# Performance work log

Measured on AMD Instinct MI355X. Metric: run time of the kernel, lower is better.

Reference implementation:

```python
"""Hybrid decoder layer: conditioned macaron SwiGLU FFNs around a parallel-branch token mixer.

One layer (DEPTH layers in general), all mixers causal:
  h = x + 0.5 * gate1(c) * SwiGLU_1(adaLN_1(RMSNorm(x), c))
  u = adaLN_2(RMSNorm(h), c)
  [q_sb,k_sb,v_sb | q_dn,k_dn,v_dn,z_dn,b_dn,a_dn | r_sb,r_dn] = u @ W_in   (one combined projection)
  y_sb = Up_sb(StickBreakingAttention(QKNorm(q_sb), QKNorm(k_sb), v_sb))   (8 heads x 64)
  y_dn = Up_dn(GatedDeltaNet(conv+silu(q,k,v), beta, decay, out-gate z))     (4 heads x 128)
  h = h + gate2(c) * W_out(sigmoid(r_sb) * y_sb + sigmoid(r_dn) * y_dn)
  out = h + 0.5 * gate3(c) * SwiGLU_2(adaLN_3(RMSNorm(h), c))
Inputs: x (BATCH, SEQ, D_MODEL), c (BATCH, D_MODEL), per-layer weights stacked on a leading DEPTH axis.
Output: (BATCH, SEQ, D_MODEL).
"""
import jax, jax.numpy as jnp
from jax import lax
import numpy as np

D_MODEL = 1024
BATCH = 8
SEQ = 2048
DEPTH = 1

SB_HEADS = 8
SB_HEAD_DIM = 64
SB_BLOCK = 128
DN_HEADS = 4
DN_KEY_DIM = 128
DN_VALUE_DIM = 128
DN_CONV = 4
DN_CHUNK = 64
D_FF = 2816
N_MOD = 9
EPS = 1e-6

SB_W = SB_HEADS * SB_HEAD_DIM
DN_QK_W = DN_HEADS * DN_KEY_DIM
DN_V_W = DN_HEADS * DN_VALUE_DIM
IN_SPLITS = (SB_W, SB_W, SB_W, DN_QK_W, DN_QK_W, DN_V_W, DN_V_W, DN_HEADS, DN_HEADS, D_MODEL, D_MODEL)
IN_WIDTH = 3 * SB_W + 2 * DN_QK_W + 2 * DN_V_W + 2 * DN_HEADS + 2 * D_MODEL


def rms_norm(x, gain):
    xf = x.astype(jnp.float32)
    y = xf * lax.rsqrt(jnp.mean(xf * xf, axis=-1, keepdims=True) + EPS)
    return (y * gain.astype(jnp.float32)).astype(x.dtype)


def l2_norm(x):
    xf = x.astype(jnp.float32)
    return xf * lax.rsqrt(jnp.sum(xf * xf, axis=-1, keepdims=True) + EPS)


def modulate(x, shift, scale):
    return x * (1.0 + scale) + shift


def swiglu(u, w_in, w_out):
    a, b = jnp.split(u @ w_in, 2, axis=-1)
    return (jax.nn.silu(a) * b) @ w_out


def causal_depthwise_conv(x, w):
    k = w.shape[0]
    return lax.conv_general_dilated(
        x, w[:, None, :].astype(x.dtype), window_strides=(1,), padding=[(k - 1, 0)],
        dimension_numbers=("NWC", "WIO", "NWC"), feature_group_count=x.shape[-1])


def stick_breaking_attention(q, k, v):
    seq = q.shape[2]
    scale = SB_HEAD_DIM ** -0.5
    outs = []
    for blk in range(seq // SB_BLOCK):
        start = blk * SB_BLOCK
        end = start + SB_BLOCK
        qb = q[:, :, start:end]
        kb = k[:, :, :end]
        vb = v[:, :, :end]
        z = jnp.einsum("bhqd,bhkd->bhqk", qb, kb, preferred_element_type=jnp.float32) * scale
        t_pos = start + jnp.arange(SB_BLOCK)[:, None]
        s_pos = jnp.arange(end)[None, :]
        causal = s_pos < t_pos
        log_beta = jax.nn.log_sigmoid(z)
        log_keep = jnp.where(causal, jax.nn.log_sigmoid(-z), 0.0)
        later = lax.cumsum(log_keep, axis=3, reverse=True) - log_keep
        w = jnp.where(causal, jnp.exp(log_beta + later), 0.0)
        outs.append(jnp.einsum("bhqk,bhkd->bhqd", w.astype(v.dtype), vb))
    return jnp.concatenate(outs, axis=2)


def gated_delta_rule_chunked(q, k, v, g, beta):
    bsz, seq, nh, dk = q.shape
    dv = v.shape[-1]
    c = DN_CHUNK
    n = seq // c
    f32 = jnp.float32
    q = q.astype(f32) * (dk ** -0.5)
    chunk = lambda a: a.astype(f32).transpose(0, 2, 1, 3).reshape(bsz, nh, n, c, a.shape[-1])
    q, k, v = chunk(q), chunk(k), chunk(v)
    g = jnp.cumsum(g.astype(f32).transpose(0, 2, 1).reshape(bsz, nh, n, c), axis=-1)
    beta = beta.astype(f32).transpose(0, 2, 1).reshape(bsz, nh, n, c)
    kb = k * beta[..., None]
    vb = v * beta[..., None]
    incl = jnp.tril(jnp.ones((c, c), dtype=bool))
    strict = jnp.tril(jnp.ones((c, c), dtype=bool), -1)
    diff = g[..., :, None] - g[..., None, :]
    decay = jnp.where(incl, jnp.exp(jnp.where(incl, diff, 0.0)), 0.0)
    lower = jnp.where(strict, jnp.einsum("bhnid,bhnjd->bhnij", kb, k) * decay, 0.0)
    rhs = jnp.concatenate([vb, kb * jnp.exp(g)[..., None]], axis=-1)
    sol = lax.linalg.triangular_solve(lower, rhs, left_side=True, lower=True, unit_diagonal=True)
    u, w = sol[..., :dv], sol[..., dv:]
    a_qk = jnp.where(incl, jnp.einsum("bhnid,bhnjd->bhnij", q, k) * decay, 0.0)

    def step(state, inp):
        q_c, k_c, u_c, w_c, g_c, a_c = inp
        v_new = u_c - jnp.matmul(w_c, state)
        o = jnp.matmul(q_c * jnp.exp(g_c)[..., None], state) + jnp.matmul(a_c, v_new)
        g_last = g_c[..., -1]
        k_dec = k_c * jnp.exp(g_last[..., None] - g_c)[..., None]
        state = state * jnp.exp(g_last)[..., None, None] + jnp.einsum("bhcd,bhce->bhde", k_dec, v_new)
        return state, o

    xs = tuple(jnp.moveaxis(a, 2, 0) for a in (q, k, u, w, g, a_qk))
    state0 = jnp.zeros((bsz, nh, dk, dv), f32)
    _, o = lax.scan(step, state0, xs)
    o = jnp.moveaxis(o, 0, 2).reshape(bsz, nh, seq, dv)
    return o.transpose(0, 2, 1, 3)


def hybrid_mixer(u, w_in, g_q_sb, g_k_sb, w_conv, a_log, dt_bias, g_dn_out, w_up_sb, w_up_dn, w_out):
    bsz, seq, _ = u.shape
    offsets = [int(o) for o in np.cumsum(IN_SPLITS)[:-1]]
    (q_sb, k_sb, v_sb, q_dn, k_dn, v_dn, z_dn, b_dn, a_dn, r_sb, r_dn) = jnp.split(u @ w_in, offsets, axis=-1)

    to_heads = lambda t: t.reshape(bsz, seq, SB_HEADS, SB_HEAD_DIM)
    q_a = rms_norm(to_heads(q_sb), g_q_sb).transpose(0, 2, 1, 3)
    k_a = rms_norm(to_heads(k_sb), g_k_sb).transpose(0, 2, 1, 3)
    v_a = to_heads(v_sb).transpose(0, 2, 1, 3)
    y_sb = stick_breaking_attention(q_a, k_a, v_a)
    y_sb = y_sb.transpose(0, 2, 1, 3).reshape(bsz, seq, SB_W) @ w_up_sb

    qkv = jax.nn.silu(causal_depthwise_conv(jnp.concatenate([q_dn, k_dn, v_dn], axis=-1), w_conv))
    q_b, k_b, v_b = jnp.split(qkv, [DN_QK_W, 2 * DN_QK_W], axis=-1)
    q_b = l2_norm(q_b.reshape(bsz, seq, DN_HEADS, DN_KEY_DIM))
    k_b = l2_norm(k_b.reshape(bsz, seq, DN_HEADS, DN_KEY_DIM))
    v_b = v_b.reshape(bsz, seq, DN_HEADS, DN_VALUE_DIM)
    beta = jax.nn.sigmoid(b_dn.astype(jnp.float32))
    g = -jnp.exp(a_log.astype(jnp.float32)) * jax.nn.softplus(a_dn.astype(jnp.float32) + dt_bias.astype(jnp.float32))
    o = gated_delta_rule_chunked(q_b, k_b, v_b, g, beta)
    o = rms_norm(o, g_dn_out) * jax.nn.silu(z_dn.reshape(bsz, seq, DN_HEADS, DN_VALUE_DIM).astype(jnp.float32))
    y_dn = o.reshape(bsz, seq, DN_V_W).astype(u.dtype) @ w_up_dn

    merged = jax.nn.sigmoid(r_sb) * y_sb + jax.nn.sigmoid(r_dn) * y_dn
    return merged @ w_out


def setup_inputs(seed: int = 0) -> dict:
    key = jax.random.key(seed)
    ks = jax.random.split(key, 24)
    nrm = lambda k, shape, fan_in: jax.random.normal(k, shape, jnp.float32) * (fan_in ** -0.5)
    gain = lambda k, shape: 1.0 + 0.02 * jax.random.normal(k, shape, jnp.float32)
    dt = jnp.exp(jax.random.uniform(ks[14], (DEPTH, DN_HEADS), jnp.float32, np.log(1e-3), np.log(1e-1)))
    return {
        "x": jax.random.normal(ks[0], (BATCH, SEQ, D_MODEL), jnp.float32),
        "c": jax.random.normal(ks[1], (BATCH, D_MODEL), jnp.float32),
        "w_ada": nrm(ks[2], (DEPTH, D_MODEL, N_MOD * D_MODEL), D_MODEL),
        "b_ada": 0.02 * jax.random.normal(ks[3], (DEPTH, N_MOD * D_MODEL), jnp.float32),
        "g_ffn1": gain(ks[4], (DEPTH, D_MODEL)),
        "w_ffn1_in": nrm(ks[5], (DEPTH, D_MODEL, 2 * D_FF), D_MODEL),
        "w_ffn1_out": nrm(ks[6], (DEPTH, D_FF, D_MODEL), D_FF),
        "g_mix": gain(ks[7], (DEPTH, D_MODEL)),
        "w_in": nrm(ks[8], (DEPTH, D_MODEL, IN_WIDTH), D_MODEL),
        "g_q_sb": gain(ks[9], (DEPTH, SB_HEAD_DIM)),
        "g_k_sb": gain(ks[10], (DEPTH, SB_HEAD_DIM)),
        "w_conv": nrm(ks[11], (DEPTH, DN_CONV, 2 * DN_QK_W + DN_V_W), DN_CONV),
        "a_log": jnp.log(jax.random.uniform(ks[12], (DEPTH, DN_HEADS), jnp.float32, 1.0, 16.0)),
        "dt_bias": dt + jnp.log(-jnp.expm1(-dt)),
        "g_dn_out": gain(ks[13], (DEPTH, DN_VALUE_DIM)),
        "w_up_sb": nrm(ks[15], (DEPTH, SB_W, D_MODEL), SB_W),
        "w_up_dn": nrm(ks[16], (DEPTH, DN_V_W, D_MODEL), DN_V_W),
        "w_out": nrm(ks[17], (DEPTH, D_MODEL, D_MODEL), D_MODEL),
        "g_ffn2": gain(ks[18], (DEPTH, D_MODEL)),
        "w_ffn2_in": nrm(ks[19], (DEPTH, D_MODEL, 2 * D_FF), D_MODEL),
        "w_ffn2_out": nrm(ks[20], (DEPTH, D_FF, D_MODEL), D_FF),
    }


def reference(x, c, w_ada, b_ada, g_ffn1, w_ffn1_in, w_ffn1_out, g_mix, w_in, g_q_sb, g_k_sb, w_conv,
              a_log, dt_bias, g_dn_out, w_up_sb, w_up_dn, w_out, g_ffn2, w_ffn2_in, w_ffn2_out):
    h = x
    cond = jax.nn.silu(c)
    for l in range(DEPTH):
        mod = cond @ w_ada[l] + b_ada[l]
        sh1, sc1, gt1, sh2, sc2, gt2, sh3, sc3, gt3 = [m[:, None, :] for m in jnp.split(mod, N_MOD, axis=-1)]
        u = modulate(rms_norm(h, g_ffn1[l]), sh1, sc1)
        h = h + 0.5 * gt1 * swiglu(u, w_ffn1_in[l], w_ffn1_out[l])
        u = modulate(rms_norm(h, g_mix[l]), sh2, sc2)
        h = h + gt2 * hybrid_mixer(u, w_in[l], g_q_sb[l], g_k_sb[l], w_conv[l], a_log[l], dt_bias[l],
                                   g_dn_out[l], w_up_sb[l], w_up_dn[l], w_out[l])
        u = modulate(rms_norm(h, g_ffn2[l]), sh3, sc3)
        h = h + 0.5 * gt3 * swiglu(u, w_ffn2_in[l], w_ffn2_out[l])
    return h.astype(x.dtype)
```

## Files before the change

### kernel.hip

```cpp
#include <hip/hip_runtime.h>
#include <hip/hip_cooperative_groups.h>
#include <cstdio>
namespace cg = cooperative_groups;

#define LAS __attribute__((address_space(3)))
typedef unsigned short bf16_t;
typedef short bf16x8 __attribute__((ext_vector_type(8)));
typedef float f32x4 __attribute__((ext_vector_type(4)));
typedef unsigned u32x4 __attribute__((ext_vector_type(4)));
typedef unsigned u32x2 __attribute__((ext_vector_type(2)));
typedef float f32x16 __attribute__((ext_vector_type(16)));
typedef float f32x2 __attribute__((ext_vector_type(2)));
typedef __bf16 nbf16x2 __attribute__((ext_vector_type(2)));

constexpr int T = 16384, D = 1024, SEQ = 2048, NB = 8, FF = 2816, NIN = 5632, INW = 5640, NMOD = 9216;
constexpr int C_QSB = 0, C_KSB = 512, C_VSB = 1024, C_QDN = 1536, C_KDN = 2048, C_VDN = 2560, C_ZDN = 3072, C_RSB = 3584, C_RDN = 4608;
constexpr float EPS = 1e-6f;
constexpr int LDS_BYTES = 131072 + 64;
constexpr size_t MiB = 1024 * 1024;
constexpr size_t WS_MOD = 0, WS_BG = 512 * 1024, WS_SS = 242 * MiB, WS_W = 2 * MiB;
constexpr size_t W_FFIN = WS_W, W_FFOUT = W_FFIN + (size_t)2 * FF * D * 2, W_IN = W_FFOUT + (size_t)D * FF * 2, W_UPSB = W_IN + (size_t)NIN * D * 2,
                 W_UPDN = W_UPSB + (size_t)D * 512 * 2, W_OUT = W_UPDN + (size_t)D * 512 * 2, W_END = W_OUT + (size_t)D * D * 2;
constexpr size_t WS_U = 34 * MiB, WS_P = 66 * MiB;
static_assert(W_END <= WS_U, "weights overflow");
constexpr size_t WS_EGL = 384 * 1024, WS_CTR = 400 * 1024, WS_BAR = 416 * 1024;
constexpr size_t WS_VT = W_FFIN;
static_assert((size_t)T * 512 * 2 <= W_IN - W_FFIN, "Vt overflow");

enum { I_X = 0, I_C, I_WADA, I_BADA, I_GFFN1, I_WFFN1IN, I_WFFN1OUT, I_GMIX, I_WIN, I_GQSB, I_GKSB, I_WCONV, I_ALOG, I_DTBIAS, I_GDNOUT, I_WUPSB, I_WUPDN, I_WOUT, I_GFFN2, I_WFFN2IN, I_WFFN2OUT, N_IN };
struct Params { const float* in[N_IN]; float* out; unsigned char* ws; };

__device__ __forceinline__ float bf_lo(unsigned w) { return __uint_as_float(w << 16); }
__device__ __forceinline__ float bf_hi(unsigned w) { return __uint_as_float(w & 0xffff0000u); }
__device__ __forceinline__ float bf2f(bf16_t b) { return __uint_as_float(((unsigned)b) << 16); }
__device__ __forceinline__ unsigned pk2(float lo, float hi) { unsigned r; asm("v_cvt_pk_bf16_f32 %0, %1, %2" : "=v"(r) : "v"(lo), "v"(hi)); return r; }
__device__ __forceinline__ unsigned cpk2(float lo, float hi) { const f32x2 v = {lo, hi}; return __builtin_bit_cast(unsigned, __builtin_convertvector(v, nbf16x2)); }
__device__ __forceinline__ bf16_t f2bf(float f) { return (bf16_t)(pk2(f, 0.f) & 0xffffu); }
__device__ __forceinline__ float fexp(float x) { return __builtin_amdgcn_exp2f(x * 1.4426950408889634f); }
__device__ __forceinline__ float flog(float x) { return __builtin_amdgcn_logf(x) * 0.6931471805599453f; }
__device__ __forceinline__ float fsigmoid(float x) { return __builtin_amdgcn_rcpf(1.f + fexp(-x)); }
__device__ __forceinline__ float fsilu(float x) { return x * fsigmoid(x); }
__device__ __forceinline__ float fsoftplus(float x) { return fmaxf(x, 0.f) + flog(1.f + fexp(-fabsf(x))); }
__device__ __forceinline__ float wave_sum(float v) {
#pragma unroll
    for (int o = 1; o < 64; o <<= 1) v += __shfl_xor(v, o);
    return v;
}
#define LDS_WAIT() asm volatile("s_waitcnt lgkmcnt(0)" ::: "memory")

namespace pg8 {
constexpr int BM = 256, BK = 64, HALF = 128, HTB = HALF * BK * 2, STAGE_BYTES = 8 * HTB, NXCD = 8, WGM = 8;
__host__ __device__ __forceinline__ int lds_byte(int r, int c) { const int st = (r >> 4) * 2 + (c >> 5), rr = r & 15, cc = c & 31, ob = rr * 64 + cc * 2; return st * 1024 + (ob ^ (((ob >> 9) & 1) << 5)); }
__host__ __device__ __forceinline__ void stage_rc(int b, int& R, int& C) { const int st = b / 1024, sb = b % 1024, swz = sb ^ (((sb >> 9) & 1) << 5); R = (st >> 1) * 16 + swz / 64; C = (st & 1) * 32 + (swz % 64) / 2; }
__host__ __device__ __forceinline__ int perm32(int rho) { const int n = rho >> 4, i = rho & 15; return 8 * (i >> 2) + 4 * n + (i & 3); }
struct Unit { int pm, pn; };
struct Gemm { const bf16_t* A; const bf16_t* Bt; int M, N, K, lda; };
struct StaticOrder {
    int nM, nN, nwg, G, c;
    __host__ __device__ void init(int M, int N, int G_, int c_) { nM = M / BM; nN = N / BM; nwg = nM * nN; G = G_; c = c_; }
    __host__ __device__ bool next(int i, Unit& u) const {
        const long L = (long)i * G + c; if (L >= nwg) return false;
        int wgid = (int)L; { const int q = nwg / NXCD, r = nwg % NXCD, xcd = wgid % NXCD, off = wgid / NXCD; wgid = (xcd < r ? xcd * (q + 1) : r * (q + 1) + (xcd - r) * q) + off; }
        const int nig = WGM * nN, gid = wgid / nig, fm = gid * WGM, gsz = (nM - fm) < WGM ? (nM - fm) : WGM;
        u.pm = fm + ((wgid % nig) % gsz); u.pn = (wgid % nig) / gsz; return true;
    }
};
template <class Epi>
__device__ __forceinline__ void gemm_phase(LAS unsigned char* lds, const Gemm g, const StaticOrder& S, const Epi& E) {
    int tid = threadIdx.x; asm volatile("" : "+v"(tid));
    const int wid = __builtin_amdgcn_readfirstlane(tid >> 6), lane = tid & 63, wr = wid >> 2, wc = wid & 3, fr = lane & 15, fq = lane >> 4;
    const int K = g.K, nt = K / BK, lda = g.lda;
    unsigned voffA[2], voffB[2];
#pragma unroll
    for (int i = 0; i < 2; ++i) { int R, C; stage_rc(tid * 16 + i * 8192, R, C); const int Rb = Epi::PERM ? ((R & ~31) + perm32(R & 31)) : R;
        voffA[i] = (unsigned)(R * lda + C) * 2u; voffB[i] = (unsigned)(Rb * K + C) * 2u; }
    const size_t kstep = (size_t)(BK * 2);
    const size_t hstepA = (size_t)HALF * lda * 2, hstepB = (size_t)HALF * K * 2;
    const size_t tstepA = 2 * hstepA, tstepB = 2 * hstepB;
    const unsigned ldsw = (unsigned)wid * 1024u;
    const int aoff = lds_byte(wr * 64 + fr, fq * 8), boff = lds_byte(wc * 32 + fr, fq * 8);
#define PG8_SA(b, h) (((b) * 2 + (h)) * HTB)
#define PG8_SB(b, h) ((4 + (b) * 2 + (h)) * HTB)
#define PG8_STAGE(bufoff, gbase, voff) do { _Pragma("unroll") for (int _i = 0; _i < 2; ++_i) \
        __builtin_amdgcn_global_load_lds((const unsigned*)((const char*)(gbase) + (voff)[_i]), (LAS unsigned*)(lds + (bufoff) + ldsw + _i * 8192), 16, 0, 0); } while (0)
#define PG8_LDA(dst, b, h) do { _Pragma("unroll") for (int m = 0; m < 4; ++m) _Pragma("unroll") for (int k = 0; k < 2; ++k) dst[m][k] = *(const LAS bf16x8*)(lds + PG8_SA(b, h) + aoff + m * 2048 + k * 1024); } while (0)
#define PG8_LDB(dst, b, h) do { _Pragma("unroll") for (int n = 0; n < 2; ++n) _Pragma("unroll") for (int k = 0; k < 2; ++k) dst[n][k] = *(const LAS bf16x8*)(lds + PG8_SB(b, h) + boff + n * 2048 + k * 1024); } while (0)
#define PG8_MMA(ai, bj, At, Bt) do { __builtin_amdgcn_s_setprio(1); _Pragma("unroll") for (int m = 0; m < 4; ++m) _Pragma("unroll") for (int n = 0; n < 2; ++n) _Pragma("unroll") for (int k = 0; k < 2; ++k) \
        acc[ai][bj][m][n] = __builtin_amdgcn_mfma_f32_16x16x32_bf16(Bt[n][k], At[m][k], acc[ai][bj][m][n], 0, 0, 0); __builtin_amdgcn_s_setprio(0); } while (0)
#define PG8_WAIT_V(n) asm volatile("s_waitcnt vmcnt(" #n ")" ::: "memory")
#define PG8_WAIT_L(n) asm volatile("s_waitcnt lgkmcnt(" #n ")" ::: "memory")
#define PG8_BAR __builtin_amdgcn_s_barrier()
#define PG8_SCHED __builtin_amdgcn_sched_barrier(0)
    Unit cur, nxt; int ui = 0;
    if (!S.next(0, cur)) return;
    f32x4 acc[2][2][4][2];
#pragma unroll
    for (int a = 0; a < 2; ++a)
#pragma unroll
        for (int b = 0; b < 2; ++b)
#pragma unroll
            for (int m = 0; m < 4; ++m)
#pragma unroll
                for (int n = 0; n < 2; ++n) acc[a][b][m][n] = (f32x4){0.f, 0.f, 0.f, 0.f};
    bf16x8 At[4][2], B0[2][2], B1[2][2];
    const char* cA = (const char*)g.A + (size_t)cur.pm * tstepA; const char* cB = (const char*)g.Bt + (size_t)cur.pn * tstepB;
    PG8_STAGE(PG8_SB(0, 0), cB, voffB); PG8_STAGE(PG8_SA(0, 0), cA, voffA); PG8_STAGE(PG8_SB(0, 1), cB + hstepB, voffB); PG8_STAGE(PG8_SA(0, 1), cA + hstepA, voffA);
    if (wr == 1) PG8_BAR;
    PG8_WAIT_V(4); PG8_BAR;
    PG8_STAGE(PG8_SB(1, 0), cB + kstep, voffB); PG8_STAGE(PG8_SA(1, 0), cA + kstep, voffA); PG8_STAGE(PG8_SB(1, 1), cB + hstepB + kstep, voffB);
    PG8_WAIT_V(6); PG8_BAR;
    for (;;) {
        const bool has_next = S.next(ui + 1, nxt);
        const char* nA = has_next ? (const char*)g.A + (size_t)nxt.pm * tstepA : cA; const char* nB = has_next ? (const char*)g.Bt + (size_t)nxt.pn * tstepB : cB;
        for (int t = 0; t < nt; t += 2) {
            const bool last = (t == nt - 2);
            const char* a1 = cA + (size_t)(t + 1) * kstep;
            const char* a2 = last ? nA : cA + (size_t)(t + 2) * kstep; const char* b2 = last ? nB : cB + (size_t)(t + 2) * kstep;
            const char* a3 = a2 + kstep; const char* b3 = b2 + kstep;
            PG8_LDB(B0, 0, 0); PG8_SCHED; PG8_LDA(At, 0, 0); PG8_STAGE(PG8_SA(1, 1), a1 + hstepA, voffA);
            PG8_WAIT_L(8); PG8_BAR; PG8_WAIT_L(0); PG8_MMA(0, 0, At, B0); PG8_BAR; PG8_SCHED;
            PG8_LDB(B1, 0, 1); PG8_STAGE(PG8_SB(0, 0), b2, voffB);
            PG8_BAR; PG8_WAIT_L(0); PG8_MMA(0, 1, At, B1); PG8_BAR;
            PG8_LDA(At, 0, 1); PG8_STAGE(PG8_SA(0, 0), a2, voffA);
            PG8_BAR; PG8_WAIT_L(0); PG8_MMA(1, 0, At, B0); PG8_BAR; PG8_SCHED;
            PG8_STAGE(PG8_SB(0, 1), b2 + hstepB, voffB);
            PG8_WAIT_V(6); PG8_BAR; PG8_MMA(1, 1, At, B1); PG8_BAR;
            PG8_LDB(B0, 1, 0); PG8_SCHED; PG8_LDA(At, 1, 0); PG8_STAGE(PG8_SA(0, 1), a2 + hstepA, voffA);
            PG8_WAIT_L(8); PG8_BAR; PG8_WAIT_L(0); PG8_MMA(0, 0, At, B0); PG8_BAR; PG8_SCHED;
            PG8_LDB(B1, 1, 1); PG8_STAGE(PG8_SB(1, 0), b3, voffB);
            PG8_BAR; PG8_WAIT_L(0); PG8_MMA(0, 1, At, B1); PG8_BAR;
            PG8_LDA(At, 1, 1); PG8_STAGE(PG8_SA(1, 0), a3, voffA);
            PG8_BAR; PG8_WAIT_L(0); PG8_MMA(1, 0, At, B0); PG8_BAR; PG8_SCHED;
            PG8_STAGE(PG8_SB(1, 1), b3 + hstepB, voffB);
            PG8_WAIT_V(6); PG8_BAR; PG8_MMA(1, 1, At, B1); PG8_BAR;
        }
        E(acc, cur, wr, wc, fr, fq);
        if (!has_next) break;
#pragma unroll
        for (int a = 0; a < 2; ++a)
#pragma unroll
            for (int b = 0; b < 2; ++b)
#pragma unroll
                for (int m = 0; m < 4; ++m)
#pragma unroll
                    for (int n = 0; n < 2; ++n) acc[a][b][m][n] = (f32x4){0.f, 0.f, 0.f, 0.f};
        cur = nxt; cA = nA; cB = nB; ++ui;
    }
    PG8_WAIT_V(0);
    if (wr == 0) PG8_BAR;
    PG8_BAR;
#undef PG8_SA
#undef PG8_SB
#undef PG8_STAGE
#undef PG8_LDA
#undef PG8_LDB
#undef PG8_MMA
#undef PG8_WAIT_V
#undef PG8_WAIT_L
#undef PG8_BAR
#undef PG8_SCHED
}
}

typedef const f32x4 (&AccRef)[2][2][4][2];
struct EpiBf16 {
    static constexpr bool PERM = true;
    bf16_t* O; int ldc;
    __device__ __forceinline__ void operator()(AccRef acc, const pg8::Unit& u, int wr, int wc, int fr, int fq) const {
        const int row0 = u.pm * 256 + wr * 64 + fr, col0 = u.pn * 256 + wc * 32 + 8 * fq;
#pragma unroll
        for (int ai = 0; ai < 2; ++ai)
#pragma unroll
            for (int m = 0; m < 4; ++m) { bf16_t* rowp = O + (size_t)(row0 + ai * 128 + m * 16) * ldc + col0;
#pragma unroll
                for (int bj = 0; bj < 2; ++bj) { const f32x4 v0 = acc[ai][bj][m][0], v1 = acc[ai][bj][m][1];
                    u32x4 w; w.x = pk2(v0[0], v0[1]); w.y = pk2(v0[2], v0[3]); w.z = pk2(v1[0], v1[1]); w.w = pk2(v1[2], v1[3]);
                    *(u32x4*)(rowp + bj * 128) = w; } }
    }
};
struct EpiSwiGLU {
    static constexpr bool PERM = true;
    bf16_t* O; int ldc;
    __device__ __forceinline__ void operator()(AccRef acc, const pg8::Unit& u, int wr, int wc, int fr, int fq) const {
        const int row0 = u.pm * 256 + wr * 64 + fr, col0 = u.pn * 128 + wc * 32 + 8 * fq;
#pragma unroll
        for (int ai = 0; ai < 2; ++ai)
#pragma unroll
            for (int m = 0; m < 4; ++m) { bf16_t* rowp = O + (size_t)(row0 + ai * 128 + m * 16) * ldc + col0;
                float r[8];
#pragma unroll
                for (int n = 0; n < 2; ++n)
#pragma unroll
                    for (int j = 0; j < 4; ++j) { const float a = acc[ai][0][m][n][j], b = acc[ai][1][m][n][j]; r[n * 4 + j] = fsilu(a) * b; }
                u32x4 w; w.x = pk2(r[0], r[1]); w.y = pk2(r[2], r[3]); w.z = pk2(r[4], r[5]); w.w = pk2(r[6], r[7]);
                *(u32x4*)rowp = w; }
    }
};
struct EpiResid {
    static constexpr bool PERM = false;
    const float* base; float* out; const float* gate; float scale;
    __device__ __forceinline__ void operator()(AccRef acc, const pg8::Unit& u, int wr, int wc, int fr, int fq) const {
        const int row0 = u.pm * 256 + wr * 64 + fr, col0 = u.pn * 256 + wc * 32 + 4 * fq;
        const float* gp = gate + (size_t)(u.pm >> 3) * NMOD + col0;
        f32x4 gv[2][2];
#pragma unroll
        for (int bj = 0; bj < 2; ++bj)
#pragma unroll
            for (int n = 0; n < 2; ++n) gv[bj][n] = *(const f32x4*)(gp + bj * 128 + n * 16) * scale;
#pragma unroll
        for (int ai = 0; ai < 2; ++ai)
#pragma unroll
            for (int m = 0; m < 4; ++m) { const size_t off = (size_t)(row0 + ai * 128 + m * 16) * D + col0;
#pragma unroll
                for (int bj = 0; bj < 2; ++bj)
#pragma unroll
                    for (int n = 0; n < 2; ++n) { const f32x4 bs = *(const f32x4*)(base + off + bj * 128 + n * 16);
                        *(f32x4*)(out + off + bj * 128 + n * 16) = bs + gv[bj][n] * acc[ai][bj][m][n]; } }
    }
};
template <bool ACCUM> struct EpiGate {
    static constexpr bool PERM = true;
    const bf16_t* R; bf16_t* O;
    __device__ __forceinline__ void operator()(AccRef acc, const pg8::Unit& u, int wr, int wc, int fr, int fq) const {
        const int row0 = u.pm * 256 + wr * 64 + fr, col0 = u.pn * 256 + wc * 32 + 8 * fq;
#pragma unroll
        for (int ai = 0; ai < 2; ++ai)
#pragma unroll
            for (int m = 0; m < 4; ++m) { const size_t row = (size_t)(row0 + ai * 128 + m * 16);
#pragma unroll
                for (int bj = 0; bj < 2; ++bj) { const u32x4 rw = *(const u32x4*)(R + row * NIN + col0 + bj * 128);
                    bf16_t* op = O + row * D + col0 + bj * 128;
                    const f32x4 v0 = acc[ai][bj][m][0], v1 = acc[ai][bj][m][1];
                    float r[8] = {fsigmoid(bf_lo(rw.x)) * v0[0], fsigmoid(bf_hi(rw.x)) * v0[1], fsigmoid(bf_lo(rw.y)) * v0[2], fsigmoid(bf_hi(rw.y)) * v0[3],
                                  fsigmoid(bf_lo(rw.z)) * v1[0], fsigmoid(bf_hi(rw.z)) * v1[1], fsigmoid(bf_lo(rw.w)) * v1[2], fsigmoid(bf_hi(rw.w)) * v1[3]};
                    if (ACCUM) { const u32x4 pw = *(const u32x4*)op;
                        r[0] += bf_lo(pw.x); r[1] += bf_hi(pw.x); r[2] += bf_lo(pw.y); r[3] += bf_hi(pw.y); r[4] += bf_lo(pw.z); r[5] += bf_hi(pw.z); r[6] += bf_lo(pw.w); r[7] += bf_hi(pw.w); }
                    u32x4 w; w.x = pk2(r[0], r[1]); w.y = pk2(r[2], r[3]); w.z = pk2(r[4], r[5]); w.w = pk2(r[6], r[7]);
                    *(u32x4*)op = w; } }
    }
};
template <class Epi> __device__ __forceinline__ void run_gemm(LAS unsigned char* lds, const bf16_t* A, int lda, const bf16_t* Bt, int N, int K, const Epi& E) {
    pg8::Gemm g{A, Bt, T, N, K, lda}; pg8::StaticOrder S; S.init(T, N, (int)gridDim.x, (int)blockIdx.x);
    pg8::gemm_phase<Epi>(lds, g, S, E);
}

__device__ __forceinline__ void transpose_item(const float* W, int ldw, int s0, int k0, bf16_t* WT, int ldk, int d0, LAS float* scr, int lane) {
#pragma unroll 8
    for (int i = 0; i < 32; ++i) { const int kk = 2 * i + (lane >> 5); scr[kk * 33 + (lane & 31)] = W[(size_t)(k0 + kk) * ldw + s0 + (lane & 31)]; }
    LDS_WAIT();
    const int c = lane & 7;
#pragma unroll
    for (int j = 0; j < 4; ++j) { const int n = (lane >> 3) + 8 * j; const LAS float* s = scr + (8 * c) * 33 + n;
        u32x4 o; o.x = pk2(s[0 * 33], s[1 * 33]); o.y = pk2(s[2 * 33], s[3 * 33]); o.z = pk2(s[4 * 33], s[5 * 33]); o.w = pk2(s[6 * 33], s[7 * 33]);
        *(u32x4*)(WT + (size_t)(d0 + n) * ldk + k0 + 8 * c) = o; }
    LDS_WAIT();
}
__device__ __forceinline__ void ffn_weight_items(const float* w_in, const float* w_out, bf16_t* wt_in, bf16_t* wt_out, LAS float* scr, int gw, int ngw, int lane) {
    for (int it = gw; it < 2816 + 1408; it += ngw) {
        if (it < 2816) { const int kb = it / 176, nb = it % 176, d0 = nb * 32, pn = d0 >> 8, bj = (d0 >> 7) & 1, c = d0 & 127, s0 = bj * FF + pn * 128 + c;
            transpose_item(w_in, 2 * FF, s0, kb * 64, wt_in, D, d0, scr, lane); }
        else { const int r = it - 2816, kb = r / 32, nb = r % 32; transpose_item(w_out, D, nb * 32, kb * 64, wt_out, FF, nb * 32, scr, lane); }
    }
}
__device__ __forceinline__ void mixer_weight_items(const Params& p, LAS float* scr, int gw, int ngw, int lane) {
    unsigned char* ws = p.ws;
    for (int it = gw; it < 2816 + 256 + 256 + 512; it += ngw) {
        int r = it;
        if (r < 2816) { const int kb = r / 176, nb = r % 176, d0 = nb * 32, s0 = d0 < C_RSB ? d0 : d0 + 8; transpose_item(p.in[I_WIN], INW, s0, kb * 64, (bf16_t*)(ws + W_IN), D, d0, scr, lane); continue; } r -= 2816;
        if (r < 256) { const int kb = r / 32, nb = r % 32; transpose_item(p.in[I_WUPSB], D, nb * 32, kb * 64, (bf16_t*)(ws + W_UPSB), 512, nb * 32, scr, lane); continue; } r -= 256;
        if (r < 256) { const int kb = r / 32, nb = r % 32; transpose_item(p.in[I_WUPDN], D, nb * 32, kb * 64, (bf16_t*)(ws + W_UPDN), 512, nb * 32, scr, lane); continue; } r -= 256;
        { const int kb = r / 32, nb = r % 32; transpose_item(p.in[I_WOUT], D, nb * 32, kb * 64, (bf16_t*)(ws + W_OUT), D, nb * 32, scr, lane); }
    }
}
__device__ __forceinline__ void mod_item(const Params& p, LAS unsigned char* lds, int cb, int tid, int wave, int lane) {
    LAS float* sc = (LAS float*)lds; LAS float* red = (LAS float*)(lds + 32768);
    for (int i = tid; i < NB * D; i += 512) sc[i] = fsilu(p.in[I_C][i]);
    __syncthreads();
    const float* wa = p.in[I_WADA] + cb * 64 + lane;
    float acc[NB];
#pragma unroll
    for (int b = 0; b < NB; ++b) acc[b] = 0.f;
    for (int k = wave * 128; k < wave * 128 + 128; k += 4) {
        float w[4];
#pragma unroll
        for (int e = 0; e < 4; ++e) w[e] = wa[(size_t)(k + e) * NMOD];
#pragma unroll
        for (int b = 0; b < NB; ++b) { const f32x4 s = *(const LAS f32x4*)(sc + b * D + k); acc[b] += s[0] * w[0] + s[1] * w[1] + s[2] * w[2] + s[3] * w[3]; }
    }
#pragma unroll
    for (int b = 0; b < NB; ++b) red[(wave * NB + b) * 64 + lane] = acc[b];
    __syncthreads();
    { const int b = tid >> 6; float s = p.in[I_BADA][cb * 64 + lane];
#pragma unroll
        for (int w = 0; w < 8; ++w) s += red[(w * NB + b) * 64 + lane];
        ((float*)(p.ws + WS_MOD))[b * NMOD + cb * 64 + lane] = s; }
    __syncthreads();
}

template <bool DN>
__device__ __forceinline__ void norm_mod_phase(const Params& p, LAS unsigned char* lds, const float* src, const float* gain, int midx, bf16_t* dst, int tid, int wave, int lane) {
    const float* mod = (const float*)(p.ws + WS_MOD);
    LAS float* wl = (LAS float*)lds;
    if (DN) { for (int i = tid; i < D * 8; i += 512) { const int k = i >> 3, j = i & 7; wl[8 * k + 4 * (k >> 2) + j] = p.in[I_WIN][(size_t)k * INW + C_RSB + j]; } __syncthreads(); }
    f32x4 g4[4];
#pragma unroll
    for (int j = 0; j < 4; ++j) g4[j] = ((const f32x4*)gain)[lane + 64 * j];
    for (int row = blockIdx.x * 8 + wave; row < T; row += gridDim.x * 8) {
        const int b = row >> 11;
        const f32x4* xr = (const f32x4*)(src + (size_t)row * D) + lane;
        const f32x4* shp = (const f32x4*)(mod + (size_t)b * NMOD + midx * D) + lane; const f32x4* scp = shp + D / 4;
        f32x4 v[4]; float ss = 0.f;
#pragma unroll
        for (int j = 0; j < 4; ++j) { v[j] = xr[64 * j]; ss += (v[j][0] * v[j][0] + v[j][1] * v[j][1]) + (v[j][2] * v[j][2] + v[j][3] * v[j][3]); }
        const float rstd = 1.0f / sqrtf(wave_sum(ss) * (1.f / D) + EPS);
        u32x2* o8 = (u32x2*)(dst + (size_t)row * D) + lane;
        float dot[8];
        if (DN) {
#pragma unroll
            for (int e = 0; e < 8; ++e) dot[e] = 0.f; }
#pragma unroll
        for (int j = 0; j < 4; ++j) { const f32x4 sh = shp[64 * j], sc = scp[64 * j];
            const f32x4 uu = v[j] * rstd * g4[j] * (sc + 1.0f) + sh;
            u32x2 w; w.x = pk2(uu[0], uu[1]); w.y = pk2(uu[2], uu[3]); o8[64 * j] = w;
            if (DN) {
#pragma unroll
                for (int e = 0; e < 4; ++e) { const int k = 4 * lane + 256 * j + e; const LAS f32x4* wp = (const LAS f32x4*)(wl + 8 * k + 4 * (k >> 2)); const f32x4 w0 = wp[0], w1 = wp[1];
                    dot[0] += uu[e] * w0[0]; dot[1] += uu[e] * w0[1]; dot[2] += uu[e] * w0[2]; dot[3] += uu[e] * w0[3];
                    dot[4] += uu[e] * w1[0]; dot[5] += uu[e] * w1[1]; dot[6] += uu[e] * w1[2]; dot[7] += uu[e] * w1[3]; } } }
        if (DN) {
#pragma unroll
            for (int e = 0; e < 8; ++e) dot[e] = wave_sum(dot[e]);
            float mine = dot[0];
#pragma unroll
            for (int e = 1; e < 8; ++e) mine = (lane == e) ? dot[e] : mine;
            if (lane < 8) { float r;
                if (lane < 4) r = 1.0f / (1.0f + expf(-mine));
                else { const int hh = lane - 4; const float a = mine + p.in[I_DTBIAS][hh]; const float sp = a > 20.f ? a : log1pf(expf(a)); r = -expf(p.in[I_ALOG][hh]) * sp; }
                ((float*)(p.ws + WS_BG))[(size_t)row * 8 + lane] = r; } }
    }
    if (DN) __syncthreads();
// ... 430 lines not shown
        if ((++sp & 255u) == 0u) { if (xb_ld(&bar[XB_TMO])) break; if (sp > XB_SPIN_CAP) { atomicAdd(&bar[XB_TMO], 1u); break; } }
    }
    nloc = mine > 0u ? mine : 1u; nx = cnt > 0u ? cnt : 1u;
}
__device__ __forceinline__ void xcd_barrier(const XcdBarrier& b) {
    asm volatile("s_waitcnt vmcnt(0)" ::: "memory");
    __syncthreads();
    if (threadIdx.x == 0) {
        unsigned* bar = b.bar;
        __builtin_amdgcn_s_waitcnt(0);
        unsigned nloc = b.st[0], nx = b.st[1];
        if (nloc == 0u) { xcd_barrier_complete(bar, b.x, nloc, nx); b.st[0] = nloc; b.st[1] = nx; }
        const unsigned old = xb_add(&bar[XB_XSUB(b.x)], 1u);
        const unsigned gen = old / nloc;
        if (old + 1u == (gen + 1u) * nloc) {
            __builtin_amdgcn_fence(__ATOMIC_RELEASE, "agent");
            asm volatile("s_waitcnt vmcnt(0)" ::: "memory");
            const unsigned og = xb_add(&bar[XB_TOP], 1u);
            const unsigned tg = og / nx;
            if (og + 1u == (tg + 1u) * nx) xb_add(&bar[XB_TOPGEN], 1u);
            else XB_SPIN(xb_ld(&bar[XB_TOPGEN]) == tg, bar);
            __builtin_amdgcn_fence(__ATOMIC_ACQUIRE, "agent");
            xb_add(&bar[XB_XGEN(b.x)], 1u);
            asm volatile("s_waitcnt vmcnt(0)" ::: "memory");
        } else {
            XB_SPIN(xb_ld(&bar[XB_XGEN(b.x)]) == gen, bar);
            __builtin_amdgcn_fence(__ATOMIC_ACQUIRE, "agent");
            asm volatile("s_waitcnt vmcnt(0)" ::: "memory");
        }
    }
    __syncthreads();
}

#ifndef PHMASK
#define PHMASK 0xFFFF
#endif
#define PH(n) ((PHMASK >> (n)) & 1)
#ifndef PROBE
#define PROBE 0
#endif
#define REP(g) for (int _rep = 0; _rep < ((PROBE == (g)) ? 2 : 1); ++_rep)
__global__ void __launch_bounds__(512, 2) fwd_megakernel(Params p) {
    extern __shared__ __attribute__((aligned(16))) unsigned char lds_raw[];
    LAS unsigned char* lds = (LAS unsigned char*)lds_raw;
    cg::grid_group grid = cg::this_grid();
    const int tid = threadIdx.x, lane = tid & 63, wave = __builtin_amdgcn_readfirstlane(tid >> 6);
    const int G = gridDim.x, gw = wave * G + blockIdx.x, ngw = G * 8;
    unsigned char* ws = p.ws;
    bf16_t* U = (bf16_t*)(ws + WS_U); bf16_t* P = (bf16_t*)(ws + WS_P);
    const float* mod = (const float*)(ws + WS_MOD);
    LAS float* scr = (LAS float*)(lds + wave * 16384);

    unsigned* barw = (unsigned*)(ws + WS_BAR);
    if (blockIdx.x == 0) {
        if (tid == 0) __hip_atomic_store((unsigned*)(ws + WS_CTR), 0u, __ATOMIC_RELAXED, __HIP_MEMORY_SCOPE_AGENT);
        if (tid == 1) __hip_atomic_store(&barw[XB_TMO], 0u, __ATOMIC_RELAXED, __HIP_MEMORY_SCOPE_AGENT);
        if (tid == 2) __hip_atomic_store(&barw[XB_TOP], 0u, __ATOMIC_RELAXED, __HIP_MEMORY_SCOPE_AGENT);
        if (tid == 3) __hip_atomic_store(&barw[XB_TOPGEN], 0u, __ATOMIC_RELAXED, __HIP_MEMORY_SCOPE_AGENT);
        if (tid >= 64 && tid < 80) { const int j = tid - 64; __hip_atomic_store(&barw[XB_XCNT(j)], 0u, __ATOMIC_RELAXED, __HIP_MEMORY_SCOPE_AGENT); __hip_atomic_store(&barw[XB_XSUB(j)], 0u, __ATOMIC_RELAXED, __HIP_MEMORY_SCOPE_AGENT); __hip_atomic_store(&barw[XB_XGEN(j)], 0u, __ATOMIC_RELAXED, __HIP_MEMORY_SCOPE_AGENT); }
    }
    volatile LAS unsigned* bst = (volatile LAS unsigned*)(lds + 131072);
    if (tid < 2) bst[tid] = 0u;
    __syncthreads();
    REP(1) { if (PH(0)) for (int it = blockIdx.x; it < NMOD / 64; it += G) mod_item(p, lds, it, tid, wave, lane);
    if (PH(0)) ffn_weight_items(p.in[I_WFFN1IN], p.in[I_WFFN1OUT], (bf16_t*)(ws + W_FFIN), (bf16_t*)(ws + W_FFOUT), scr, gw, ngw, lane);
    if (PH(0)) mixer_weight_items(p, scr, gw, ngw, lane); __syncthreads(); }
    grid.sync();
    const XcdBarrier xbar = xcd_barrier_post(barw, bst);
    if (PROBE == 3) for (int i = 0; i < 16; ++i) xcd_barrier(xbar);
    REP(1) if (PH(1)) norm_mod_phase<false>(p, lds, p.in[I_X], p.in[I_GFFN1], 0, U, tid, wave, lane);
    xcd_barrier(xbar);
    REP(2) if (PH(2)) run_gemm(lds, U, D, (const bf16_t*)(ws + W_FFIN), 2 * FF, D, EpiSwiGLU{P, FF});
    xcd_barrier(xbar);
    REP(2) if (PH(3)) run_gemm(lds, P, FF, (const bf16_t*)(ws + W_FFOUT), D, FF, EpiResid{p.in[I_X], p.out, mod + 2 * D, 0.5f});
    xcd_barrier(xbar);
    REP(1) if (PH(4)) norm_mod_phase<true>(p, lds, p.out, p.in[I_GMIX], 3, U, tid, wave, lane);
    xcd_barrier(xbar);
    REP(2) if (PH(5)) run_gemm(lds, U, D, (const bf16_t*)(ws + W_IN), NIN, D, EpiBf16{P, NIN});
    xcd_barrier(xbar);
    if (PH(6)) prep_phase(p, wave, lane);
    xcd_barrier(xbar);
    if (PH(7)) for (int it = blockIdx.x; it < 1024; it += G) gdn_chunk_prep(p, lds, it, tid, wave, lane);
    xcd_barrier(xbar);
    if (PH(15)) for (int it = blockIdx.x; it < 32; it += G) gdn_scan_block(p, lds, it, tid, wave, lane);
    if (PH(8)) { unsigned* ctr = (unsigned*)(ws + WS_CTR);
        for (;;) { unsigned idx = 0; if (lane == 0) idx = atomicAdd(ctr, 1u); idx = __builtin_amdgcn_readfirstlane(idx);
            if (idx >= 4096u) break;
            attn_item_mfma(P, (const bf16_t*)(ws + WS_VT), (int)(idx & 63u), 63 - (int)(idx >> 6), lane); } }
    xcd_barrier(xbar);
    if (PH(9)) gdn_finalize_phase(p, wave, lane);
    xcd_barrier(xbar);
    if (PH(10)) run_gemm(lds, P + C_QSB, NIN, (const bf16_t*)(ws + W_UPSB), D, 512, EpiGate<false>{P + C_RSB, U});
    if (PH(10)) run_gemm(lds, P + C_VDN, NIN, (const bf16_t*)(ws + W_UPDN), D, 512, EpiGate<true>{P + C_RDN, U});
    xcd_barrier(xbar);
    if (PH(11)) run_gemm(lds, U, D, (const bf16_t*)(ws + W_OUT), D, D, EpiResid{p.out, p.out, mod + 5 * D, 1.0f});
    xcd_barrier(xbar);
    REP(1) if (PH(12)) norm_mod_phase<false>(p, lds, p.out, p.in[I_GFFN2], 6, U, tid, wave, lane);
    __syncthreads();
    if (PH(12)) ffn_weight_items(p.in[I_WFFN2IN], p.in[I_WFFN2OUT], (bf16_t*)(ws + W_FFIN), (bf16_t*)(ws + W_FFOUT), scr, gw, ngw, lane);
    xcd_barrier(xbar);
    REP(2) if (PH(13)) run_gemm(lds, U, D, (const bf16_t*)(ws + W_FFIN), 2 * FF, D, EpiSwiGLU{P, FF});
    xcd_barrier(xbar);
    if (PH(14)) run_gemm(lds, P, FF, (const bf16_t*)(ws + W_FFOUT), D, FF, EpiResid{p.out, p.out, mod + 8 * D, 0.5f});
}

extern "C" void kernel_launch(void* const* d_in, const int* in_sizes, int n_in, void* d_out, int out_size, void* d_ws, size_t ws_size, hipStream_t stream) {
    static int grid_blocks = 0;
    if (!grid_blocks) {
        int dev = 0, cus = 0, per_cu = 0;
        (void)hipGetDevice(&dev);
        (void)hipDeviceGetAttribute(&cus, hipDeviceAttributeMultiprocessorCount, dev);
        (void)hipFuncSetAttribute((const void*)fwd_megakernel, hipFuncAttributeMaxDynamicSharedMemorySize, LDS_BYTES);
        (void)hipOccupancyMaxActiveBlocksPerMultiprocessor(&per_cu, (const void*)fwd_megakernel, 512, LDS_BYTES);
        if (per_cu < 1) { fprintf(stderr, "occupancy query says %d blocks/CU\n", per_cu); per_cu = 1; }
        grid_blocks = cus;
    }
    Params p{};
    for (int i = 0; i < N_IN; ++i) p.in[i] = (const float*)d_in[i];
    p.out = (float*)d_out; p.ws = (unsigned char*)d_ws;
    void* args[] = {&p};
    hipError_t e = hipLaunchCooperativeKernel((const void*)fwd_megakernel, dim3(grid_blocks), dim3(512), args, LDS_BYTES, stream);
    if (e != hipSuccess) fprintf(stderr, "cooperative launch failed: %s (grid %d)\n", hipGetErrorString(e), grid_blocks);
}
```

Baseline: 1.371 ms.

## Fuse the two up-projection GEMMs into one K-split GEMM with a mid-loop gate rescale

The two Up_sb and Up_dn GEMMs become one K=1024 GEMM. The A pointer jumps from the sb-attention columns to the dn columns halfway through K, and a mid-loop hook rescales the accumulators by sigmoid(r_sb)/sigmoid(r_dn), so the final epilogue applies only sigmoid(r_dn). This removes one GEMM pass and the bf16 read-modify-write of the intermediate output, at the cost of some precision risk from the ratio rescale. The change also replaces the initial grid.sync with a host memset plus an XCD barrier, batches weight loads in the transpose and modulation-matvec loops, and packs both up-projection weights into one transposed buffer.

After: 1.331 ms. 2.9% less time.

```diff
diff --git a/kernel.hip b/kernel.hip
--- a/kernel.hip
+++ b/kernel.hip
@@ -54,7 +54,7 @@
 __host__ __device__ __forceinline__ void stage_rc(int b, int& R, int& C) { const int st = b / 1024, sb = b % 1024, swz = sb ^ (((sb >> 9) & 1) << 5); R = (st >> 1) * 16 + swz / 64; C = (st & 1) * 32 + (swz % 64) / 2; }
 __host__ __device__ __forceinline__ int perm32(int rho) { const int n = rho >> 4, i = rho & 15; return 8 * (i >> 2) + 4 * n + (i & 3); }
 struct Unit { int pm, pn; };
-struct Gemm { const bf16_t* A; const bf16_t* Bt; int M, N, K, lda; };
+struct Gemm { const bf16_t* A; const bf16_t* Bt; int M, N, K, lda; int jt; int jbytes; };
 struct StaticOrder {
     int nM, nN, nwg, G, c;
     __host__ __device__ void init(int M, int N, int G_, int c_) { nM = M / BM; nN = N / BM; nwg = nM * nN; G = G_; c = c_; }
@@ -114,9 +114,10 @@
         const char* nA = has_next ? (const char*)g.A + (size_t)nxt.pm * tstepA : cA; const char* nB = has_next ? (const char*)g.Bt + (size_t)nxt.pn * tstepB : cB;
         for (int t = 0; t < nt; t += 2) {
             const bool last = (t == nt - 2);
-            const char* a1 = cA + (size_t)(t + 1) * kstep;
-            const char* a2 = last ? nA : cA + (size_t)(t + 2) * kstep; const char* b2 = last ? nB : cB + (size_t)(t + 2) * kstep;
+            const char* a1 = cA + (size_t)(t + 1) * kstep + (t + 1 >= g.jt ? g.jbytes : 0);
+            const char* a2 = last ? nA : cA + (size_t)(t + 2) * kstep + (t + 2 >= g.jt ? g.jbytes : 0); const char* b2 = last ? nB : cB + (size_t)(t + 2) * kstep;
             const char* a3 = a2 + kstep; const char* b3 = b2 + kstep;
+            if constexpr (Epi::HAS_MID) { if (t == g.jt) E.mid(acc, cur, wr, wc, fr, fq); }
             PG8_LDB(B0, 0, 0); PG8_SCHED; PG8_LDA(At, 0, 0); PG8_STAGE(PG8_SA(1, 1), a1 + hstepA, voffA);
             PG8_WAIT_L(8); PG8_BAR; PG8_WAIT_L(0); PG8_MMA(0, 0, At, B0); PG8_BAR; PG8_SCHED;
             PG8_LDB(B1, 0, 1); PG8_STAGE(PG8_SB(0, 0), b2, voffB);
@@ -164,7 +165,7 @@
 
 typedef const f32x4 (&AccRef)[2][2][4][2];
 struct EpiBf16 {
-    static constexpr bool PERM = true;
+    static constexpr bool PERM = true, HAS_MID = false;
     bf16_t* O; int ldc;
     __device__ __forceinline__ void operator()(AccRef acc, const pg8::Unit& u, int wr, int wc, int fr, int fq) const {
         const int row0 = u.pm * 256 + wr * 64 + fr, col0 = u.pn * 256 + wc * 32 + 8 * fq;
@@ -179,7 +180,7 @@
     }
 };
 struct EpiSwiGLU {
-    static constexpr bool PERM = true;
+    static constexpr bool PERM = true, HAS_MID = false;
     bf16_t* O; int ldc;
     __device__ __forceinline__ void operator()(AccRef acc, const pg8::Unit& u, int wr, int wc, int fr, int fq) const {
         const int row0 = u.pm * 256 + wr * 64 + fr, col0 = u.pn * 128 + wc * 32 + 8 * fq;
@@ -197,7 +198,7 @@
     }
 };
 struct EpiResid {
-    static constexpr bool PERM = false;
+    static constexpr bool PERM = false, HAS_MID = false;
     const float* base; float* out; const float* gate; float scale;
     __device__ __forceinline__ void operator()(AccRef acc, const pg8::Unit& u, int wr, int wc, int fr, int fq) const {
         const int row0 = u.pm * 256 + wr * 64 + fr, col0 = u.pn * 256 + wc * 32 + 4 * fq;
@@ -218,9 +219,24 @@
                         *(f32x4*)(out + off + bj * 128 + n * 16) = bs + gv[bj][n] * acc[ai][bj][m][n]; } }
     }
 };
-template <bool ACCUM> struct EpiGate {
-    static constexpr bool PERM = true;
-    const bf16_t* R; bf16_t* O;
+struct EpiGateFused {
+    static constexpr bool PERM = true, HAS_MID = true;
+    const bf16_t* Rsb; const bf16_t* Rdn; bf16_t* O;
+    __device__ __forceinline__ void mid(f32x4 (&acc)[2][2][4][2], const pg8::Unit& u, int wr, int wc, int fr, int fq) const {
+        int row0 = u.pm * 256 + wr * 64 + fr, col0 = u.pn * 256 + wc * 32 + 8 * fq;
+        asm volatile("" : "+v"(row0), "+v"(col0));
+#pragma unroll
+        for (int ai = 0; ai < 2; ++ai)
+#pragma unroll
+            for (int m = 0; m < 4; ++m) { const size_t row = (size_t)(row0 + ai * 128 + m * 16);
+#pragma unroll
+                for (int bj = 0; bj < 2; ++bj) { const u32x4 a = *(const u32x4*)(Rsb + row * NIN + col0 + bj * 128), d = *(const u32x4*)(Rdn + row * NIN + col0 + bj * 128);
+                    const float ra[8] = {bf_lo(a.x), bf_hi(a.x), bf_lo(a.y), bf_hi(a.y), bf_lo(a.z), bf_hi(a.z), bf_lo(a.w), bf_hi(a.w)};
+                    const float rd[8] = {bf_lo(d.x), bf_hi(d.x), bf_lo(d.y), bf_hi(d.y), bf_lo(d.z), bf_hi(d.z), bf_lo(d.w), bf_hi(d.w)};
+#pragma unroll
+                    for (int e = 0; e < 8; ++e) { const float q = (1.0f + fexp(-rd[e])) * __builtin_amdgcn_rcpf(1.0f + fexp(-ra[e])); acc[ai][bj][m][e >> 2][e & 3] *= q; }
+                    asm volatile("" ::: "memory"); } }
+    }
     __device__ __forceinline__ void operator()(AccRef acc, const pg8::Unit& u, int wr, int wc, int fr, int fq) const {
         const int row0 = u.pm * 256 + wr * 64 + fr, col0 = u.pn * 256 + wc * 32 + 8 * fq;
 #pragma unroll
@@ -228,25 +244,25 @@
 #pragma unroll
             for (int m = 0; m < 4; ++m) { const size_t row = (size_t)(row0 + ai * 128 + m * 16);
 #pragma unroll
-                for (int bj = 0; bj < 2; ++bj) { const u32x4 rw = *(const u32x4*)(R + row * NIN + col0 + bj * 128);
-                    bf16_t* op = O + row * D + col0 + bj * 128;
+                for (int bj = 0; bj < 2; ++bj) { const u32x4 d = *(const u32x4*)(Rdn + row * NIN + col0 + bj * 128);
                     const f32x4 v0 = acc[ai][bj][m][0], v1 = acc[ai][bj][m][1];
-                    float r[8] = {fsigmoid(bf_lo(rw.x)) * v0[0], fsigmoid(bf_hi(rw.x)) * v0[1], fsigmoid(bf_lo(rw.y)) * v0[2], fsigmoid(bf_hi(rw.y)) * v0[3],
-                                  fsigmoid(bf_lo(rw.z)) * v1[0], fsigmoid(bf_hi(rw.z)) * v1[1], fsigmoid(bf_lo(rw.w)) * v1[2], fsigmoid(bf_hi(rw.w)) * v1[3]};
-                    if (ACCUM) { const u32x4 pw = *(const u32x4*)op;
-                        r[0] += bf_lo(pw.x); r[1] += bf_hi(pw.x); r[2] += bf_lo(pw.y); r[3] += bf_hi(pw.y); r[4] += bf_lo(pw.z); r[5] += bf_hi(pw.z); r[6] += bf_lo(pw.w); r[7] += bf_hi(pw.w); }
+                    const float r[8] = {fsigmoid(bf_lo(d.x)) * v0[0], fsigmoid(bf_hi(d.x)) * v0[1], fsigmoid(bf_lo(d.y)) * v0[2], fsigmoid(bf_hi(d.y)) * v0[3],
+                                        fsigmoid(bf_lo(d.z)) * v1[0], fsigmoid(bf_hi(d.z)) * v1[1], fsigmoid(bf_lo(d.w)) * v1[2], fsigmoid(bf_hi(d.w)) * v1[3]};
                     u32x4 w; w.x = pk2(r[0], r[1]); w.y = pk2(r[2], r[3]); w.z = pk2(r[4], r[5]); w.w = pk2(r[6], r[7]);
-                    *(u32x4*)op = w; } }
+                    *(u32x4*)(O + row * D + col0 + bj * 128) = w; } }
     }
 };
-template <class Epi> __device__ __forceinline__ void run_gemm(LAS unsigned char* lds, const bf16_t* A, int lda, const bf16_t* Bt, int N, int K, const Epi& E) {
-    pg8::Gemm g{A, Bt, T, N, K, lda}; pg8::StaticOrder S; S.init(T, N, (int)gridDim.x, (int)blockIdx.x);
+template <class Epi> __device__ __forceinline__ void run_gemm(LAS unsigned char* lds, const bf16_t* A, int lda, const bf16_t* Bt, int N, int K, const Epi& E, int jt = 1 << 30, int jbytes = 0) {
+    pg8::Gemm g{A, Bt, T, N, K, lda, jt, jbytes}; pg8::StaticOrder S; S.init(T, N, (int)gridDim.x, (int)blockIdx.x);
     pg8::gemm_phase<Epi>(lds, g, S, E);
 }
 
 __device__ __forceinline__ void transpose_item(const float* W, int ldw, int s0, int k0, bf16_t* WT, int ldk, int d0, LAS float* scr, int lane) {
-#pragma unroll 8
-    for (int i = 0; i < 32; ++i) { const int kk = 2 * i + (lane >> 5); scr[kk * 33 + (lane & 31)] = W[(size_t)(k0 + kk) * ldw + s0 + (lane & 31)]; }
+    float tv[32];
+#pragma unroll
+    for (int i = 0; i < 32; ++i) tv[i] = W[(size_t)(k0 + 2 * i + (lane >> 5)) * ldw + s0 + (lane & 31)];
+#pragma unroll
+    for (int i = 0; i < 32; ++i) scr[(2 * i + (lane >> 5)) * 33 + (lane & 31)] = tv[i];
     LDS_WAIT();
     const int c = lane & 7;
 #pragma unroll
@@ -267,8 +283,8 @@
     for (int it = gw; it < 2816 + 256 + 256 + 512; it += ngw) {
         int r = it;
         if (r < 2816) { const int kb = r / 176, nb = r % 176, d0 = nb * 32, s0 = d0 < C_RSB ? d0 : d0 + 8; transpose_item(p.in[I_WIN], INW, s0, kb * 64, (bf16_t*)(ws + W_IN), D, d0, scr, lane); continue; } r -= 2816;
-        if (r < 256) { const int kb = r / 32, nb = r % 32; transpose_item(p.in[I_WUPSB], D, nb * 32, kb * 64, (bf16_t*)(ws + W_UPSB), 512, nb * 32, scr, lane); continue; } r -= 256;
-        if (r < 256) { const int kb = r / 32, nb = r % 32; transpose_item(p.in[I_WUPDN], D, nb * 32, kb * 64, (bf16_t*)(ws + W_UPDN), 512, nb * 32, scr, lane); continue; } r -= 256;
+        if (r < 256) { const int kb = r / 32, nb = r % 32; transpose_item(p.in[I_WUPSB], D, nb * 32, kb * 64, (bf16_t*)(ws + W_UPSB), D, nb * 32, scr, lane); continue; } r -= 256;
+        if (r < 256) { const int kb = r / 32, nb = r % 32; transpose_item(p.in[I_WUPDN], D, nb * 32, kb * 64, (bf16_t*)(ws + W_UPSB) + 512, D, nb * 32, scr, lane); continue; } r -= 256;
         { const int kb = r / 32, nb = r % 32; transpose_item(p.in[I_WOUT], D, nb * 32, kb * 64, (bf16_t*)(ws + W_OUT), D, nb * 32, scr, lane); }
     }
 }
@@ -280,12 +296,14 @@
     float acc[NB];
 #pragma unroll
     for (int b = 0; b < NB; ++b) acc[b] = 0.f;
-    for (int k = wave * 128; k < wave * 128 + 128; k += 4) {
-        float w[4];
-#pragma unroll
-        for (int e = 0; e < 4; ++e) w[e] = wa[(size_t)(k + e) * NMOD];
-#pragma unroll
-        for (int b = 0; b < NB; ++b) { const f32x4 s = *(const LAS f32x4*)(sc + b * D + k); acc[b] += s[0] * w[0] + s[1] * w[1] + s[2] * w[2] + s[3] * w[3]; }
+    for (int k = wave * 128; k < wave * 128 + 128; k += 16) {
+        float w[16];
+#pragma unroll
+        for (int e = 0; e < 16; ++e) w[e] = wa[(size_t)(k + e) * NMOD];
+#pragma unroll
+        for (int b = 0; b < NB; ++b)
+#pragma unroll
+            for (int e4 = 0; e4 < 4; ++e4) { const f32x4 s = *(const LAS f32x4*)(sc + b * D + k + 4 * e4); acc[b] += s[0] * w[4 * e4] + s[1] * w[4 * e4 + 1] + s[2] * w[4 * e4 + 2] + s[3] * w[4 * e4 + 3]; }
     }
 #pragma unroll
     for (int b = 0; b < NB; ++b) red[(wave * NB + b) * 64 + lane] = acc[b];
@@ -822,21 +840,15 @@
     LAS float* scr = (LAS float*)(lds + wave * 16384);
 
     unsigned* barw = (unsigned*)(ws + WS_BAR);
-    if (blockIdx.x == 0) {
-        if (tid == 0) __hip_atomic_store((unsigned*)(ws + WS_CTR), 0u, __ATOMIC_RELAXED, __HIP_MEMORY_SCOPE_AGENT);
-        if (tid == 1) __hip_atomic_store(&barw[XB_TMO], 0u, __ATOMIC_RELAXED, __HIP_MEMORY_SCOPE_AGENT);
-        if (tid == 2) __hip_atomic_store(&barw[XB_TOP], 0u, __ATOMIC_RELAXED, __HIP_MEMORY_SCOPE_AGENT);
-        if (tid == 3) __hip_atomic_store(&barw[XB_TOPGEN], 0u, __ATOMIC_RELAXED, __HIP_MEMORY_SCOPE_AGENT);
-        if (tid >= 64 && tid < 80) { const int j = tid - 64; __hip_atomic_store(&barw[XB_XCNT(j)], 0u, __ATOMIC_RELAXED, __HIP_MEMORY_SCOPE_AGENT); __hip_atomic_store(&barw[XB_XSUB(j)], 0u, __ATOMIC_RELAXED, __HIP_MEMORY_SCOPE_AGENT); __hip_atomic_store(&barw[XB_XGEN(j)], 0u, __ATOMIC_RELAXED, __HIP_MEMORY_SCOPE_AGENT); }
-    }
     volatile LAS unsigned* bst = (volatile LAS unsigned*)(lds + 131072);
     if (tid < 2) bst[tid] = 0u;
     __syncthreads();
+    if (p.ws == nullptr) grid.sync();
+    const XcdBarrier xbar = xcd_barrier_post(barw, bst);
     REP(1) { if (PH(0)) for (int it = blockIdx.x; it < NMOD / 64; it += G) mod_item(p, lds, it, tid, wave, lane);
     if (PH(0)) ffn_weight_items(p.in[I_WFFN1IN], p.in[I_WFFN1OUT], (bf16_t*)(ws + W_FFIN), (bf16_t*)(ws + W_FFOUT), scr, gw, ngw, lane);
     if (PH(0)) mixer_weight_items(p, scr, gw, ngw, lane); __syncthreads(); }
-    grid.sync();
-    const XcdBarrier xbar = xcd_barrier_post(barw, bst);
+    xcd_barrier(xbar);
     if (PROBE == 3) for (int i = 0; i < 16; ++i) xcd_barrier(xbar);
     REP(1) if (PH(1)) norm_mod_phase<false>(p, lds, p.in[I_X], p.in[I_GFFN1], 0, U, tid, wave, lane);
     xcd_barrier(xbar);
@@ -860,8 +872,7 @@
     xcd_barrier(xbar);
     if (PH(9)) gdn_finalize_phase(p, wave, lane);
     xcd_barrier(xbar);
-    if (PH(10)) run_gemm(lds, P + C_QSB, NIN, (const bf16_t*)(ws + W_UPSB), D, 512, EpiGate<false>{P + C_RSB, U});
-    if (PH(10)) run_gemm(lds, P + C_VDN, NIN, (const bf16_t*)(ws + W_UPDN), D, 512, EpiGate<true>{P + C_RDN, U});
+    if (PH(10)) run_gemm(lds, P + C_QSB, NIN, (const bf16_t*)(ws + W_UPSB), D, 1024, EpiGateFused{P + C_RSB, P + C_RDN, U}, 8, (C_VDN - C_QSB) * 2 - 8 * 128);
     xcd_barrier(xbar);
     if (PH(11)) run_gemm(lds, U, D, (const bf16_t*)(ws + W_OUT), D, D, EpiResid{p.out, p.out, mod + 5 * D, 1.0f});
     xcd_barrier(xbar);
@@ -888,6 +899,7 @@
     Params p{};
     for (int i = 0; i < N_IN; ++i) p.in[i] = (const float*)d_in[i];
     p.out = (float*)d_out; p.ws = (unsigned char*)d_ws;
+    (void)hipMemsetAsync((char*)d_ws + WS_CTR, 0, (WS_BAR - WS_CTR) + XCD_BAR_WORDS * 4, stream);
     void* args[] = {&p};
     hipError_t e = hipLaunchCooperativeKernel((const void*)fwd_megakernel, dim3(grid_blocks), dim3(512), args, LDS_BYTES, stream);
     if (e != hipSuccess) fprintf(stderr, "cooperative launch failed: %s (grid %d)\n", hipGetErrorString(e), grid_blocks);
```
